# Kernel optimization log

Hardware: AMD Instinct MI355X
Metric: run time of the kernel (lower is better)

## Reference

```python
import math
import jax
import jax.numpy as jnp
from jax import lax

D_MODEL = 2048
BATCH = 8
SEQ = 2048
DEPTH = 2

FOX_HEADS = 8
FOX_HEAD_DIM = 128
FOX_WIDTH = FOX_HEADS * FOX_HEAD_DIM
SSM_WIDTH = D_MODEL - FOX_WIDTH
SSM_GROUP = 16
SSM_GROUPS = SSM_WIDTH // SSM_GROUP
SSM_STATE = 64
EVEN_IN = 3 * FOX_WIDTH + FOX_HEADS + SSM_WIDTH
FORGET_BIAS_INIT = 2.0
DT_MIN = 1e-3
DT_MAX = 1e-1
SWA_HEADS = 32
SWA_KV_HEADS = 4
SWA_HEAD_DIM = 64
SWA_GROUPS = SWA_HEADS // SWA_KV_HEADS
SWA_WINDOW = 128
ODD_IN = (SWA_HEADS + 2 * SWA_KV_HEADS) * SWA_HEAD_DIM
ROPE_DIM = SWA_HEAD_DIM // 4
ROPE_THETA = 500000.0
Q_BLOCK = 128
D_FF = 5504
CONV_WIDTH = 3
LN_EPS = 1e-5
DEEPNORM_ALPHA = (2.0 * DEPTH) ** 0.25
DEEPNORM_BETA = (8.0 * DEPTH) ** -0.25
N_EVEN = (DEPTH + 1) // 2
N_ODD = DEPTH // 2


def _layer_norm(x, g, b):
    x32 = x.astype(jnp.float32)
    mu = jnp.mean(x32, axis=-1, keepdims=True)
    var = jnp.mean(jnp.square(x32 - mu), axis=-1, keepdims=True)
    y = (x32 - mu) * lax.rsqrt(var + LN_EPS)
    return (y * g.astype(jnp.float32) + b.astype(jnp.float32)).astype(x.dtype)


def _forgetting_attention(q, k, v, f_logit):
    s_len = q.shape[1]
    dh = q.shape[-1]
    scale = 1.0 / math.sqrt(dh)
    log_f = jax.nn.log_sigmoid(f_logit.astype(jnp.float32))
    c = jnp.cumsum(log_f, axis=1).transpose(0, 2, 1)
    outs = []
    for start in range(0, s_len, Q_BLOCK):
        end = start + Q_BLOCK
        s = jnp.einsum('bqhd,bkhd->bhqk', q[:, start:end], k[:, :end]).astype(jnp.float32) * scale
        s = s + c[:, :, start:end, None] - c[:, :, None, :end]
        causal = jnp.arange(start, end)[:, None] >= jnp.arange(end)[None, :]
        s = jnp.where(causal, s, -jnp.inf)
        p = jax.nn.softmax(s, axis=-1).astype(v.dtype)
        outs.append(jnp.einsum('bhqk,bkhd->bqhd', p, v[:, :end]))
    return jnp.concatenate(outs, axis=1)


def _s5_scan(u, lam_re, lam_im, log_step, b_re, b_im, c_re, c_im, d_skip):
    u32 = u.astype(jnp.float32)
    lr = lam_re.astype(jnp.float32)
    li = lam_im.astype(jnp.float32)
    dt = jnp.exp(log_step.astype(jnp.float32))[:, None]
    mag = jnp.exp(lr * dt)
    a_re = mag * jnp.cos(li * dt)
    a_im = mag * jnp.sin(li * dt)
    den = lr * lr + li * li
    xr = a_re - 1.0
    xi = a_im
    g_re = (xr * lr + xi * li) / den
    g_im = (xi * lr - xr * li) / den
    br = b_re.astype(jnp.float32)
    bi = b_im.astype(jnp.float32)
    bb_re = g_re[..., None] * br - g_im[..., None] * bi
    bb_im = g_re[..., None] * bi + g_im[..., None] * br
    bu_re = jnp.einsum('gpc,bsgc->bsgp', bb_re, u32)
    bu_im = jnp.einsum('gpc,bsgc->bsgp', bb_im, u32)

    def combine(e1, e2):
        a1r, a1i, b1r, b1i = e1
        a2r, a2i, b2r, b2i = e2
        return (a2r * a1r - a2i * a1i,
                a2r * a1i + a2i * a1r,
                a2r * b1r - a2i * b1i + b2r,
                a2r * b1i + a2i * b1r + b2i)

    s_len = u.shape[1]
    a_re_t = jnp.broadcast_to(a_re[None, None], (1, s_len) + a_re.shape)
    a_im_t = jnp.broadcast_to(a_im[None, None], (1, s_len) + a_im.shape)
    _, _, h_re, h_im = lax.associative_scan(combine, (a_re_t, a_im_t, bu_re, bu_im), axis=1)
    y = (jnp.einsum('gcp,bsgp->bsgc', c_re.astype(jnp.float32), h_re)
         - jnp.einsum('gcp,bsgp->bsgc', c_im.astype(jnp.float32), h_im)
         + d_skip.astype(jnp.float32) * u32)
    return y.astype(u.dtype)


def _partial_rope(x, positions):
    half = ROPE_DIM // 2
    inv_freq = ROPE_THETA ** (-jnp.arange(half, dtype=jnp.float32) / half)
    ang = positions.astype(jnp.float32)[..., None] * inv_freq
    cos = jnp.cos(ang)[:, :, None, :]
    sin = jnp.sin(ang)[:, :, None, :]
    xr = x[..., :ROPE_DIM].astype(jnp.float32)
    x1 = xr[..., :half]
    x2 = xr[..., half:]
    rot = jnp.concatenate([x1 * cos - x2 * sin, x2 * cos + x1 * sin], axis=-1).astype(x.dtype)
    return jnp.concatenate([rot, x[..., ROPE_DIM:]], axis=-1)


def _sliding_window_attention(q, k, v, sinks):
    bsz, s_len, _, dh = q.shape
    nb = s_len // Q_BLOCK
    scale = 1.0 / math.sqrt(dh)
    qb = q.reshape(bsz, nb, Q_BLOCK, SWA_KV_HEADS, SWA_GROUPS, dh)
    kb = k.reshape(bsz, nb, Q_BLOCK, SWA_KV_HEADS, dh)
    vb = v.reshape(bsz, nb, Q_BLOCK, SWA_KV_HEADS, dh)
    pad = ((0, 0), (1, 0), (0, 0), (0, 0), (0, 0))
    kk = jnp.concatenate([jnp.pad(kb, pad)[:, :-1], kb], axis=2)
    vv = jnp.concatenate([jnp.pad(vb, pad)[:, :-1], vb], axis=2)
    s = jnp.einsum('bnqhgd,bnkhd->bnhgqk', qb, kk).astype(jnp.float32) * scale
    qi = jnp.arange(Q_BLOCK)[:, None]
    kj = jnp.arange(2 * Q_BLOCK)[None, :]
    rel = Q_BLOCK + qi - kj
    band = (rel >= 0) & (rel < SWA_WINDOW)
    exists = (jnp.arange(nb)[:, None, None] > 0) | (kj[None] >= Q_BLOCK)
    valid = band[None] & exists
    s = jnp.where(valid[None, :, None, None], s, -jnp.inf)
    sink = jnp.broadcast_to(
        sinks.astype(jnp.float32).reshape(SWA_KV_HEADS, SWA_GROUPS)[None, None, :, :, None, None],
        s.shape[:-1] + (1,))
    p = jax.nn.softmax(jnp.concatenate([s, sink], axis=-1), axis=-1)[..., :-1]
    o = jnp.einsum('bnhgqk,bnkhd->bnqhgd', p.astype(v.dtype), vv)
    return o.reshape(bsz, s_len, SWA_HEADS * dh)


def _even_mixer(x, w_in, b_f, lam_re, lam_im, log_step, b_re, b_im, c_re, c_im, d_skip, w_glu, w_out):
    bsz, s_len, _ = x.shape
    proj = jnp.einsum('bsd,de->bse', x, w_in)
    q, k, v, f_logit, u = jnp.split(
        proj, [FOX_WIDTH, 2 * FOX_WIDTH, 3 * FOX_WIDTH, 3 * FOX_WIDTH + FOX_HEADS], axis=-1)
    hs = (bsz, s_len, FOX_HEADS, FOX_HEAD_DIM)
    fox = _forgetting_attention(q.reshape(hs), k.reshape(hs), v.reshape(hs), f_logit + b_f)
    fox = fox.reshape(bsz, s_len, FOX_WIDTH)
    y = _s5_scan(u.reshape(bsz, s_len, SSM_GROUPS, SSM_GROUP),
                 lam_re, lam_im, log_step, b_re, b_im, c_re, c_im, d_skip)
    z = jnp.einsum('bsc,ce->bse', jax.nn.gelu(y.reshape(bsz, s_len, SSM_WIDTH)), w_glu)
    ssm = z[..., :SSM_WIDTH] * jax.nn.sigmoid(z[..., SSM_WIDTH:])
    return jnp.einsum('bsc,cd->bsd', jnp.concatenate([fox, ssm], axis=-1), w_out)


def _odd_mixer(x, positions, w_in, sinks, w_out):
    bsz, s_len, _ = x.shape
    proj = jnp.einsum('bsd,de->bse', x, w_in)
    qw = SWA_HEADS * SWA_HEAD_DIM
    kw = SWA_KV_HEADS * SWA_HEAD_DIM
    q, k, v = jnp.split(proj, [qw, qw + kw], axis=-1)
    q = _partial_rope(q.reshape(bsz, s_len, SWA_HEADS, SWA_HEAD_DIM), positions)
    k = _partial_rope(k.reshape(bsz, s_len, SWA_KV_HEADS, SWA_HEAD_DIM), positions)
    v = v.reshape(bsz, s_len, SWA_KV_HEADS, SWA_HEAD_DIM)
    o = _sliding_window_attention(q, k, v, sinks)
    return jnp.einsum('bsc,cd->bsd', o, w_out)


def _conv_ffn(x, w_up, conv_w, conv_b, w_down):
    s_len = x.shape[1]
    h = jnp.einsum('bsd,df->bsf', x, w_up)
    hp = jnp.pad(h, ((0, 0), (CONV_WIDTH - 1, 0), (0, 0)))
    h = conv_b + sum(conv_w[t] * hp[:, t:t + s_len] for t in range(CONV_WIDTH))
    gate = h[..., :D_FF]
    val = h[..., D_FF:]
    return jnp.einsum('bsf,fd->bsd', jax.nn.silu(gate) * val, w_down)


def setup_inputs(seed: int = 0) -> dict:
    key = jax.random.key(seed)
    ks = jax.random.split(key, 26)
    f32 = jnp.float32

    def nrm(k, shape, scale):
        return jax.random.normal(k, shape, f32) * scale

    x = nrm(ks[0], (BATCH, SEQ, D_MODEL), 1.0)
    offs = jax.random.randint(ks[1], (BATCH, 1), 0, 1024, dtype=jnp.int32)
    positions = (offs + jnp.arange(SEQ, dtype=jnp.int32)[None, :]).astype(jnp.int32)

    ev_w_in = nrm(ks[2], (N_EVEN, D_MODEL, EVEN_IN), D_MODEL ** -0.5)
    ev_w_in = ev_w_in.at[:, :, 2 * FOX_WIDTH:3 * FOX_WIDTH].multiply(DEEPNORM_BETA)
    ev_b_f = FORGET_BIAS_INIT + nrm(ks[3], (N_EVEN, FOX_HEADS), 0.1)
    ev_lambda_re = -0.5 + nrm(ks[4], (N_EVEN, SSM_GROUPS, SSM_STATE), 0.01)
    ev_lambda_im = (math.pi * jnp.arange(SSM_STATE, dtype=f32))[None, None, :] + nrm(
        ks[5], (N_EVEN, SSM_GROUPS, SSM_STATE), 0.01)
    ev_log_step = jax.random.uniform(ks[6], (N_EVEN, SSM_GROUPS), f32,
                                     minval=math.log(DT_MIN), maxval=math.log(DT_MAX))
    ev_ssm_b_re = nrm(ks[7], (N_EVEN, SSM_GROUPS, SSM_STATE, SSM_GROUP), (2 * SSM_GROUP) ** -0.5)
    ev_ssm_b_im = nrm(ks[8], (N_EVEN, SSM_GROUPS, SSM_STATE, SSM_GROUP), (2 * SSM_GROUP) ** -0.5)
    ev_ssm_c_re = nrm(ks[9], (N_EVEN, SSM_GROUPS, SSM_GROUP, SSM_STATE), (2 * SSM_STATE) ** -0.5)
    ev_ssm_c_im = nrm(ks[10], (N_EVEN, SSM_GROUPS, SSM_GROUP, SSM_STATE), (2 * SSM_STATE) ** -0.5)
    ev_ssm_d = nrm(ks[11], (N_EVEN, SSM_GROUPS, SSM_GROUP), 1.0)
    ev_w_glu = nrm(ks[12], (N_EVEN, SSM_WIDTH, 2 * SSM_WIDTH), SSM_WIDTH ** -0.5)
    ev_w_out = nrm(ks[13], (N_EVEN, D_MODEL, D_MODEL), D_MODEL ** -0.5 * DEEPNORM_BETA)

    od_w_in = nrm(ks[14], (N_ODD, D_MODEL, ODD_IN), D_MODEL ** -0.5)
    v_start = (SWA_HEADS + SWA_KV_HEADS) * SWA_HEAD_DIM
    od_w_in = od_w_in.at[:, :, v_start:].multiply(DEEPNORM_BETA)
    od_sinks = nrm(ks[15], (N_ODD, SWA_HEADS), 0.1)
    od_w_out = nrm(ks[16], (N_ODD, SWA_HEADS * SWA_HEAD_DIM, D_MODEL),
                   (SWA_HEADS * SWA_HEAD_DIM) ** -0.5 * DEEPNORM_BETA)

    ln_mix_g = 1.0 + nrm(ks[17], (DEPTH, D_MODEL), 0.02)
    ln_mix_b = nrm(ks[18], (DEPTH, D_MODEL), 0.02)
    ffn_w_up = nrm(ks[19], (DEPTH, D_MODEL, 2 * D_FF), D_MODEL ** -0.5)
    ffn_conv_w = nrm(ks[20], (DEPTH, CONV_WIDTH, 2 * D_FF), CONV_WIDTH ** -0.5)
    ffn_conv_b = nrm(ks[21], (DEPTH, 2 * D_FF), 0.02)
    ffn_w_down = nrm(ks[22], (DEPTH, D_FF, D_MODEL), D_FF ** -0.5 * DEEPNORM_BETA)
    ln_ffn_g = 1.0 + nrm(ks[23], (DEPTH, D_MODEL), 0.02)
    ln_ffn_b = nrm(ks[24], (DEPTH, D_MODEL), 0.02)

    return {'x': x, 'positions': positions,
            'ev_w_in': ev_w_in, 'ev_b_f': ev_b_f,
            'ev_lambda_re': ev_lambda_re, 'ev_lambda_im': ev_lambda_im, 'ev_log_step': ev_log_step,
# ... rest of the reference not shown
```

## Files before the change

### kernel.hip

```cpp
#include <hip/hip_runtime.h>
#include <hip/hip_cooperative_groups.h>
#include <cstdio>
#include <cstdint>
namespace cg = cooperative_groups;

#define LAS __attribute__((address_space(3)))
#define DEV __device__ __forceinline__
typedef unsigned short bf16_t;
typedef short bf16x8 __attribute__((ext_vector_type(8)));
typedef short s16x4 __attribute__((ext_vector_type(4)));
typedef float f32x2 __attribute__((ext_vector_type(2)));
typedef float f32x4 __attribute__((ext_vector_type(4)));
typedef float f32x16 __attribute__((ext_vector_type(16)));
typedef unsigned u32x2 __attribute__((ext_vector_type(2)));
typedef unsigned u32x4 __attribute__((ext_vector_type(4)));
typedef __bf16 bf16x2_t __attribute__((ext_vector_type(2)));
typedef LAS unsigned char* ldsp;

constexpr int MTOK = 16384, DM = 2048, SEQ = 2048, NB = 8;
constexpr int DFF = 5504, NUP = 11008;
constexpr int EVEN_IN = 4104, ODD_IN = 2560;
constexpr float LN_EPS = 1e-5f;
constexpr float ALPHA = 1.4142135623730951f;
constexpr float LOG2E = 1.4426950408889634f;
constexpr float C2_FOX = 0.12751743082459868f;
constexpr float C2_SWA = 0.18033688011112042f;

constexpr size_t MiB = 1u << 20;
constexpr size_t WS_WIN0 = 0, WS_WGLU = 16 * MiB, WS_WOUT0 = 20 * MiB, WS_WIN1 = 28 * MiB, WS_WOUT1 = 38 * MiB;
constexpr size_t WS_WUP0 = 46 * MiB, WS_WUP1 = 89 * MiB, WS_WDN0 = 132 * MiB, WS_WDN1 = 154 * MiB;
constexpr size_t WS_XB = 176 * MiB;
constexpr size_t WS_ACTR = 240 * MiB;
constexpr size_t WS_QKV = WS_ACTR, WS_Y = WS_ACTR + 128 * MiB, WS_CAT = WS_ACTR + 160 * MiB, WS_ACT = WS_ACTR;
constexpr size_t WS_LOGF = 464 * MiB;
constexpr size_t WS_RAW = 465 * MiB;
constexpr size_t WS_END = 477 * MiB;

constexpr int LDS_BYTES = 147456;
constexpr int XCH_OFF = 131072;

DEV unsigned cvtpk(float lo, float hi) { f32x2 v = {lo, hi}; bf16x2_t b = __builtin_convertvector(v, bf16x2_t); return __builtin_bit_cast(unsigned, b); }
DEV float bf2f(unsigned short h) { return __builtin_bit_cast(float, (unsigned)h << 16); }
DEV float bflo(unsigned w) { return __builtin_bit_cast(float, w << 16); }
DEV float bfhi(unsigned w) { return __builtin_bit_cast(float, w & 0xffff0000u); }
DEV float fast_exp2(float x) { return __builtin_amdgcn_exp2f(x); }
DEV float fast_rcp(float x) { return __builtin_amdgcn_rcpf(x); }
DEV float sigmoidf_(float x) { return fast_rcp(1.0f + fast_exp2(-x * LOG2E)); }
DEV float siluf_(float x) { return x * sigmoidf_(x); }
DEV float gelu_tanh(float y) { const float u = 0.7978845608028654f * (y + 0.044715f * y * y * y); return y * fast_rcp(1.0f + fast_exp2(-2.0f * LOG2E * u)); }
template <int CTRL> DEV float dppf(float v) { return __builtin_bit_cast(float, __builtin_amdgcn_update_dpp(0, __builtin_bit_cast(int, v), CTRL, 0xf, 0xf, false)); }
DEV float wave_sum(float v) {
#pragma unroll
    for (int o = 1; o < 64; o <<= 1) v += __shfl_xor(v, o);
    return v;
}
#define LDS_WAIT() asm volatile("s_waitcnt lgkmcnt(0)" ::: "memory")
DEV int opaque_tid() { int t = threadIdx.x; asm volatile("" : "+v"(t)); return t; }

namespace pg8 {
constexpr int BM = 256, BK = 64, HALF = 128, HTB = HALF * BK * 2, STAGE_BYTES = 8 * HTB, NXCD = 8, WGM = 8;
__host__ __device__ __forceinline__ int lds_byte(int r, int c) { const int st = (r >> 4) * 2 + (c >> 5), rr = r & 15, cc = c & 31, ob = rr * 64 + cc * 2; return st * 1024 + (ob ^ (((ob >> 9) & 1) << 5)); }
__host__ __device__ __forceinline__ void stage_rc(int b, int& R, int& C) { const int st = b / 1024, sb = b % 1024, swz = sb ^ (((sb >> 9) & 1) << 5); R = (st >> 1) * 16 + swz / 64; C = (st & 1) * 32 + (swz % 64) / 2; }
__host__ __device__ __forceinline__ int perm32(int rho) { const int n = rho >> 4, i = rho & 15; return 8 * (i >> 2) + 4 * n + (i & 3); }
struct Unit { int pm, pn; };
struct Gemm { const bf16_t* A; const bf16_t* Bt; int M, N, K; };
struct StaticOrder {
    int nM, nN, nwg, G, c;
    __device__ void init(int M, int N, int G_, int c_) { nM = M / BM; nN = N / BM; nwg = nM * nN; G = G_; c = c_; }
    __device__ bool next(int i, Unit& u) const {
        const long L = (long)i * G + c; if (L >= nwg) return false;
        int wgid = (int)L; { const int q = nwg / NXCD, r = nwg % NXCD, xcd = wgid % NXCD, off = wgid / NXCD; wgid = (xcd < r ? xcd * (q + 1) : r * (q + 1) + (xcd - r) * q) + off; }
        const int nig = WGM * nN, gid = wgid / nig, fm = gid * WGM, gsz = (nM - fm) < WGM ? (nM - fm) : WGM;
        u.pm = fm + ((wgid % nig) % gsz); u.pn = (wgid % nig) / gsz; return true;
    }
};
typedef f32x4 Acc[2][2][4][2];

struct EpiBf16 {
    static constexpr bool PERM = true;
    bf16_t* O; int ldc; int scale_tiles; float scale0;
    DEV void operator()(Acc& acc, const Unit& u, int wr, int wc, int fr, int fq, ldsp) const {
        const int row0 = u.pm * BM + wr * 64 + fr; const int col0 = u.pn * BM + wc * 32 + 8 * fq;
        const float sc = (u.pn < scale_tiles) ? scale0 : 1.f;
#pragma unroll
        for (int ai = 0; ai < 2; ++ai)
#pragma unroll
            for (int m = 0; m < 4; ++m) { bf16_t* rowp = O + (size_t)(row0 + ai * HALF + m * 16) * ldc + col0;
#pragma unroll
                for (int bj = 0; bj < 2; ++bj) { const f32x4 v0 = acc[ai][bj][m][0] * sc, v1 = acc[ai][bj][m][1] * sc;
                    u32x4 w; w.x = cvtpk(v0[0], v0[1]); w.y = cvtpk(v0[2], v0[3]); w.z = cvtpk(v1[0], v1[1]); w.w = cvtpk(v1[2], v1[3]);
                    *(u32x4*)(rowp + bj * HALF) = w; } }
    }
};
struct EpiGlu {
    static constexpr bool PERM = true;
    bf16_t* O; int ldc;
    DEV void operator()(Acc& acc, const Unit& u, int wr, int wc, int fr, int fq, ldsp) const {
        const int row0 = u.pm * BM + wr * 64 + fr; const int col0 = u.pn * HALF + wc * 32 + 8 * fq;
#pragma unroll
        for (int ai = 0; ai < 2; ++ai)
#pragma unroll
            for (int m = 0; m < 4; ++m) { bf16_t* rowp = O + (size_t)(row0 + ai * HALF + m * 16) * ldc + col0;
                float r[8];
#pragma unroll
                for (int n = 0; n < 2; ++n)
#pragma unroll
                    for (int i = 0; i < 4; ++i) r[4 * n + i] = acc[ai][0][m][n][i] * sigmoidf_(acc[ai][1][m][n][i]);
                u32x4 w; w.x = cvtpk(r[0], r[1]); w.y = cvtpk(r[2], r[3]); w.z = cvtpk(r[4], r[5]); w.w = cvtpk(r[6], r[7]);
                *(u32x4*)rowp = w; }
    }
};
struct EpiRes {
    static constexpr bool PERM = false;
    const float* R; float* C;
    DEV void operator()(Acc& acc, const Unit& u, int wr, int wc, int fr, int fq, ldsp) const {
        const int row0 = u.pm * BM + wr * 64 + fr, col0 = u.pn * BM + wc * 32 + 4 * fq;
#pragma unroll
        for (int ai = 0; ai < 2; ++ai)
#pragma unroll
// ... 126 lines not shown
#define PG8_SB(b, h) ((4 + (b) * 2 + (h)) * HTB)
#define PG8_STAGE(bufoff, gbase, voff) do { _Pragma("unroll") for (int _i = 0; _i < 2; ++_i) \
        __builtin_amdgcn_global_load_lds((const unsigned*)((const char*)(gbase) + (voff)[_i]), (LAS unsigned*)(lds + (bufoff) + ldsw + _i * 8192), 16, 0, 0); } while (0)
#define PG8_LDA(dst, b, h) do { _Pragma("unroll") for (int m = 0; m < 4; ++m) _Pragma("unroll") for (int k = 0; k < 2; ++k) dst[m][k] = *(const LAS bf16x8*)(lds + PG8_SA(b, h) + aoff + m * 2048 + k * 1024); } while (0)
#define PG8_LDB(dst, b, h) do { _Pragma("unroll") for (int n = 0; n < 2; ++n) _Pragma("unroll") for (int k = 0; k < 2; ++k) dst[n][k] = *(const LAS bf16x8*)(lds + PG8_SB(b, h) + boff + n * 2048 + k * 1024); } while (0)
#define PG8_MMA(ai, bj, At, Bt) do { __builtin_amdgcn_s_setprio(1); _Pragma("unroll") for (int m = 0; m < 4; ++m) _Pragma("unroll") for (int n = 0; n < 2; ++n) _Pragma("unroll") for (int k = 0; k < 2; ++k) \
        acc[ai][bj][m][n] = __builtin_amdgcn_mfma_f32_16x16x32_bf16(Bt[n][k], At[m][k], acc[ai][bj][m][n], 0, 0, 0); __builtin_amdgcn_s_setprio(0); } while (0)
#define PG8_WAIT_V(n) asm volatile("s_waitcnt vmcnt(" #n ")" ::: "memory")
#define PG8_WAIT_L(n) asm volatile("s_waitcnt lgkmcnt(" #n ")" ::: "memory")
#define PG8_BAR __builtin_amdgcn_s_barrier()
#define PG8_SCHED __builtin_amdgcn_sched_barrier(0)
    Unit cur, nxt; int ui = 0;
    if (!S.next(0, cur)) return;
    Acc acc;
#pragma unroll
    for (int a = 0; a < 2; ++a)
#pragma unroll
        for (int b = 0; b < 2; ++b)
#pragma unroll
            for (int m = 0; m < 4; ++m)
#pragma unroll
                for (int n = 0; n < 2; ++n) acc[a][b][m][n] = (f32x4){0.f, 0.f, 0.f, 0.f};
    bf16x8 At[4][2], B0[2][2], B1[2][2];
    const char* cA = (const char*)g.A + (size_t)cur.pm * tstep; const char* cB = (const char*)g.Bt + (size_t)cur.pn * tstep;
    PG8_STAGE(PG8_SB(0, 0), cB, voffB); PG8_STAGE(PG8_SB(0, 1), cB + hstep, voffB); PG8_STAGE(PG8_SA(0, 0), cA, voffA); PG8_STAGE(PG8_SA(0, 1), cA + hstep, voffA);
    if (wr == 1) PG8_BAR;
    PG8_WAIT_V(2); PG8_BAR;
    PG8_STAGE(PG8_SB(1, 0), cB + kstep, voffB); PG8_STAGE(PG8_SA(1, 0), cA + kstep, voffA); PG8_STAGE(PG8_SB(1, 1), cB + hstep + kstep, voffB);
    PG8_WAIT_V(6); PG8_BAR;
    for (;;) {
        const bool has_next = S.next(ui + 1, nxt);
        const char* nA = has_next ? (const char*)g.A + (size_t)nxt.pm * tstep : cA; const char* nB = has_next ? (const char*)g.Bt + (size_t)nxt.pn * tstep : cB;
        for (int t = 0; t < nt; t += 2) {
            const bool last = (t == nt - 2);
            const char* a1 = cA + (size_t)(t + 1) * kstep;
            const char* a2 = last ? nA : cA + (size_t)(t + 2) * kstep; const char* b2 = last ? nB : cB + (size_t)(t + 2) * kstep;
            const char* a3 = a2 + kstep; const char* b3 = b2 + kstep;
            PG8_LDB(B0, 0, 0); PG8_LDB(B1, 0, 1); PG8_SCHED; PG8_LDA(At, 0, 0); PG8_STAGE(PG8_SA(1, 1), a1 + hstep, voffA);
            PG8_WAIT_V(8); PG8_WAIT_L(0); PG8_BAR; PG8_MMA(0, 0, At, B0); PG8_MMA(0, 1, At, B1); PG8_BAR; PG8_SCHED;
            PG8_LDA(At, 0, 1); PG8_STAGE(PG8_SB(0, 0), b2, voffB); PG8_STAGE(PG8_SB(0, 1), b2 + hstep, voffB); PG8_STAGE(PG8_SA(0, 0), a2, voffA);
            PG8_WAIT_V(8); PG8_WAIT_L(0); PG8_BAR; PG8_MMA(1, 0, At, B0); PG8_MMA(1, 1, At, B1); PG8_BAR; PG8_SCHED;
            PG8_LDB(B0, 1, 0); PG8_LDB(B1, 1, 1); PG8_SCHED; PG8_LDA(At, 1, 0); PG8_STAGE(PG8_SA(0, 1), a2 + hstep, voffA);
            PG8_WAIT_V(8); PG8_WAIT_L(0); PG8_BAR; PG8_MMA(0, 0, At, B0); PG8_MMA(0, 1, At, B1); PG8_BAR; PG8_SCHED;
            PG8_LDA(At, 1, 1); PG8_STAGE(PG8_SB(1, 0), b3, voffB); PG8_STAGE(PG8_SB(1, 1), b3 + hstep, voffB); PG8_STAGE(PG8_SA(1, 0), a3, voffA);
            PG8_WAIT_V(8); PG8_WAIT_L(0); PG8_BAR; PG8_MMA(1, 0, At, B0); PG8_MMA(1, 1, At, B1); PG8_BAR; PG8_SCHED;
        }
        if (wr == 0) PG8_BAR;
        E(acc, cur, wr, wc, fr, fq, lds);
        if (!has_next) break;
#pragma unroll
        for (int a = 0; a < 2; ++a)
#pragma unroll
            for (int b = 0; b < 2; ++b)
#pragma unroll
                for (int m = 0; m < 4; ++m)
#pragma unroll
                    for (int n = 0; n < 2; ++n) acc[a][b][m][n] = (f32x4){0.f, 0.f, 0.f, 0.f};
        cur = nxt; cA = nA; cB = nB; ++ui;
        if (wr == 1) PG8_BAR;
    }
    PG8_WAIT_V(0);
    PG8_BAR;
#undef PG8_SA
#undef PG8_SB
#undef PG8_STAGE
#undef PG8_LDA
#undef PG8_LDB
#undef PG8_MMA
#undef PG8_WAIT_V
#undef PG8_WAIT_L
#undef PG8_BAR
#undef PG8_SCHED
}
}

struct Args {
    const float* x; const int* pos;
    const float *ev_w_in, *ev_b_f, *lam_re, *lam_im, *log_step, *b_re, *b_im, *c_re, *c_im, *d_skip, *w_glu, *ev_w_out;
    const float *od_w_in, *od_sinks, *od_w_out, *ln_mix_g, *ln_mix_b, *w_up, *conv_w, *conv_b, *w_down, *ln_ffn_g, *ln_ffn_b;
    float* out; unsigned char* ws;
};

DEV void transpose_item(const float* __restrict__ W, int ldw, bf16_t* WT, int K, int n_dst0, int n_src0, int k0, LAS float* scr, int lane) {
#pragma unroll 8
    for (int i = 0; i < 32; ++i) { const int kk = 2 * i + (lane >> 5); scr[kk * 33 + (lane & 31)] = W[(size_t)(k0 + kk) * ldw + n_src0 + (lane & 31)]; }
    LDS_WAIT();
    const int c = lane & 7;
#pragma unroll
    for (int j = 0; j < 4; ++j) { const int n = (lane >> 3) + 8 * j; const LAS float* s = scr + (8 * c) * 33 + n;
        u32x4 o; o.x = cvtpk(s[0 * 33], s[1 * 33]); o.y = cvtpk(s[2 * 33], s[3 * 33]); o.z = cvtpk(s[4 * 33], s[5 * 33]); o.w = cvtpk(s[6 * 33], s[7 * 33]);
        *(u32x4*)(WT + (size_t)(n_dst0 + n) * K + k0 + 8 * c) = o; }
    LDS_WAIT();
}
DEV int glu_map(int n0, int half_off) { const int j = n0 >> 8, c = n0 & 255; return c < 128 ? 128 * j + c : half_off + 128 * j + (c - 128); }

DEV void phase_prologue(const Args& a, ldsp lds, int wave, int lane, int tid, int G) {
    unsigned char* ws = a.ws;
    LAS float* scr = (LAS float*)(lds + wave * 16384);
    const int gw = blockIdx.x * 8 + wave, NGW = G * 8;
    for (int it = gw; it < 44800; it += NGW) {
        int r = it;
        if (r < 4096) { const int kb = r / 128, nb = r % 128, n0 = 32 * nb; transpose_item(a.ev_w_in, EVEN_IN, (bf16_t*)(ws + WS_WIN0), 2048, n0, n0 < 3072 ? n0 : n0 + 8, 64 * kb, scr, lane); continue; } r -= 4096;
        if (r < 1024) { const int kb = r / 64, nb = r % 64, n0 = 32 * nb; transpose_item(a.w_glu, 2048, (bf16_t*)(ws + WS_WGLU), 1024, n0, glu_map(n0, 1024), 64 * kb, scr, lane); continue; } r -= 1024;
        if (r < 2048) { const int kb = r / 64, nb = r % 64, n0 = 32 * nb; transpose_item(a.ev_w_out, 2048, (bf16_t*)(ws + WS_WOUT0), 2048, n0, n0, 64 * kb, scr, lane); continue; } r -= 2048;
        if (r < 2560) { const int kb = r / 80, nb = r % 80, n0 = 32 * nb; transpose_item(a.od_w_in, ODD_IN, (bf16_t*)(ws + WS_WIN1), 2048, n0, n0, 64 * kb, scr, lane); continue; } r -= 2560;
        if (r < 2048) { const int kb = r / 64, nb = r % 64, n0 = 32 * nb; transpose_item(a.od_w_out, 2048, (bf16_t*)(ws + WS_WOUT1), 2048, n0, n0, 64 * kb, scr, lane); continue; } r -= 2048;
        if (r < 22016) { const int layer = r / 11008, r2 = r % 11008, kb = r2 / 344, nb = r2 % 344, n0 = 32 * nb;
            transpose_item(a.w_up + (size_t)layer * 2048 * NUP, NUP, (bf16_t*)(ws + (layer ? WS_WUP1 : WS_WUP0)), 2048, n0, glu_map(n0, DFF), 64 * kb, scr, lane); continue; } r -= 22016;
        { const int layer = r / 5504, r2 = r % 5504, kb = r2 / 64, nb = r2 % 64, n0 = 32 * nb;
            transpose_item(a.w_down + (size_t)layer * DFF * 2048, 2048, (bf16_t*)(ws + (layer ? WS_WDN1 : WS_WDN0)), DFF, n0, n0, 64 * kb, scr, lane); }
    }
    __syncthreads();
    LAS float* wf = (LAS float*)lds;
    for (int idx = tid; idx < 16384; idx += 512) { const int k = idx >> 3, h = idx & 7; wf[(((k & 3) * 512 + (k >> 2)) << 3) + h] = a.ev_w_in[(size_t)k * EVEN_IN + 3072 + h]; }
    __syncthreads();
    bf16_t* XB = (bf16_t*)(ws + WS_XB); float* LOGF = (float*)(ws + WS_LOGF);
    for (int row = gw; row < MTOK; row += NGW) {
        const f32x4* xr = (const f32x4*)(a.x + (size_t)row * DM) + lane;
        float dot[8];
#pragma unroll
        for (int h = 0; h < 8; ++h) dot[h] = 0.f;
#pragma unroll 1
        for (int j = 0; j < 8; ++j) { const f32x4 v = xr[64 * j];
            u32x2 o; o.x = cvtpk(v[0], v[1]); o.y = cvtpk(v[2], v[3]);
            *((u32x2*)(XB + (size_t)row * DM) + lane + 64 * j) = o;
#pragma unroll
            for (int e = 0; e < 4; ++e) { const LAS f32x4* wp = (const LAS f32x4*)(wf + ((e * 512 + lane + 64 * j) << 3)); const f32x4 wa = wp[0], wb = wp[1];
#pragma unroll
                for (int h = 0; h < 4; ++h) { dot[h] += v[e] * wa[h]; dot[4 + h] += v[e] * wb[h]; } } }
        float mine = 0.f;
#pragma unroll
        for (int h = 0; h < 8; ++h) { const float s = wave_sum(dot[h]); mine = (lane == h) ? s : mine; }
        if (lane < 8) { const float z = mine + a.ev_b_f[lane]; const float lf = fminf(z, 0.f) - logf(1.0f + expf(-fabsf(z))); LOGF[(size_t)row * 8 + lane] = lf; }
    }
}

DEV void phase_ln(const float* src, float* dst, bf16_t* xb, const float* g, const float* bt, int wave, int lane, int G) {
    const int gw = blockIdx.x * 8 + wave, NGW = G * 8;
    for (int row = gw; row < MTOK; row += NGW) {
        const f32x4* xr = (const f32x4*)(src + (size_t)row * DM) + lane;
        f32x4 v[8]; float s = 0.f;
#pragma unroll
        for (int j = 0; j < 8; ++j) { v[j] = xr[64 * j]; s += (v[j][0] + v[j][1]) + (v[j][2] + v[j][3]); }
        const float mean = wave_sum(s) * (1.f / DM); float s2 = 0.f;
#pragma unroll
        for (int j = 0; j < 8; ++j) { v[j] = v[j] - mean; s2 += (v[j][0] * v[j][0] + v[j][1] * v[j][1]) + (v[j][2] * v[j][2] + v[j][3] * v[j][3]); }
        const float rstd = 1.f / sqrtf(wave_sum(s2) * (1.f / DM) + LN_EPS);
#pragma unroll
        for (int j = 0; j < 8; ++j) { const f32x4 gg = *((const f32x4*)g + lane + 64 * j), bb = *((const f32x4*)bt + lane + 64 * j);
            const f32x4 y = v[j] * rstd * gg + bb;
            *((f32x4*)(dst + (size_t)row * DM) + lane + 64 * j) = y;
            if (xb) { u32x2 o; o.x = cvtpk(y[0], y[1]); o.y = cvtpk(y[2], y[3]); *((u32x2*)(xb + (size_t)row * DM) + lane + 64 * j) = o; } }
    }
}

DEV void phase_fixup(const float* RAW, bf16_t* ACT, const float* cw, const float* cb, int G) {
    const int NT = G * 512;
    for (int idx = blockIdx.x * 512 + opaque_tid(); idx < 64 * 2 * (DFF / 4); idx += NT) {
        const int f = (idx % (DFF / 4)) * 4, rr = (idx / (DFF / 4)) & 1, pm = idx / (2 * (DFF / 4));
        const int nl = 256 * (f >> 7) + (f & 127);
        float res[2][4];
#pragma unroll
        for (int gv = 0; gv < 2; ++gv) {
            const int nn = nl + gv * 128, ff = f + gv * DFF;
            const f32x4 c0 = *(const f32x4*)(RAW + (size_t)(pm * 4 + 0) * NUP + nn), c1 = *(const f32x4*)(RAW + (size_t)(pm * 4 + 1) * NUP + nn);
            f32x4 p2 = {0.f, 0.f, 0.f, 0.f}, p3 = {0.f, 0.f, 0.f, 0.f};
            if (pm & 7) { p2 = *(const f32x4*)(RAW + (size_t)((pm - 1) * 4 + 2) * NUP + nn); p3 = *(const f32x4*)(RAW + (size_t)((pm - 1) * 4 + 3) * NUP + nn); }
            const f32x4 w0 = *(const f32x4*)(cw + ff), w1 = *(const f32x4*)(cw + NUP + ff), w2 = *(const f32x4*)(cw + 2 * NUP + ff), bb = *(const f32x4*)(cb + ff);
            const f32x4 hm2 = rr ? p3 : p2, hm1 = rr ? c0 : p3, h0 = rr ? c1 : c0;
#pragma unroll
            for (int i = 0; i < 4; ++i) res[gv][i] = bb[i] + w0[i] * hm2[i] + w1[i] * hm1[i] + w2[i] * h0[i];
        }
        u32x2 o; o.x = cvtpk(siluf_(res[0][0]) * res[1][0], siluf_(res[0][1]) * res[1][1]); o.y = cvtpk(siluf_(res[0][2]) * res[1][2], siluf_(res[0][3]) * res[1][3]);
        *(u32x2*)(ACT + (size_t)(pm * 256 + rr) * DFF + f) = o;
    }
}

DEV void sincos_acc(float x, float& s, float& c) {
    const float k = rintf(x * 0.6366197723675814f);
    float r = fmaf(-k, 1.5707963705062866f, x); r = fmaf(-k, -4.371139006309477e-08f, r);
    const float r2 = r * r;
    const float sp = r + r * r2 * (-1.6666667e-1f + r2 * (8.3333333e-3f + r2 * (-1.9841270e-4f + r2 * 2.7557319e-6f)));
    const float cp = 1.0f + r2 * (-0.5f + r2 * (4.1666667e-2f + r2 * (-1.3888889e-3f + r2 * (2.4801587e-5f + r2 * -2.7557319e-7f))));
    const int q = ((int)k) & 3;
    s = (q == 0) ? sp : (q == 1) ? cp : (q == 2) ? -sp : -cp;
    c = (q == 0) ? cp : (q == 1) ? -sp : (q == 2) ? -cp : sp;
}
DEV void s5_wave(const Args& a, ldsp wl, int idx, int lane) {
    const int b = idx >> 6, g = idx & 63;
    const bf16_t* QKVU = (const bf16_t*)(a.ws + WS_QKV); bf16_t* Y = (bf16_t*)(a.ws + WS_Y);
    LAS float* BU = (LAS float*)wl;
    ldsp HB = wl + 18432;
    const float dt = expf(a.log_step[g]);
    const float lr = a.lam_re[g * 64 + lane], li = a.lam_im[g * 64 + lane];
    const float mag = expf(lr * dt); float sn, cs; sincos_acc(li * dt, sn, cs);
    const float ar = mag * cs, ai = mag * sn;
    const float den = lr * lr + li * li, xr = ar - 1.0f, xi = ai;
    const float gre = (xr * lr + xi * li) / den, gim = (xi * lr - xr * li) / den;
    const int hi = lane >> 5, c31 = lane & 31;
    bf16x8 Bf[4];
#pragma unroll
    for (int nb = 0; nb < 4; ++nb) { const int p2 = 32 * (nb & 1) + c31; const float gr = __shfl(gre, p2), gi = __shfl(gim, p2);
        const float* br = a.b_re + ((size_t)(g * 64 + p2) * 16 + 8 * hi); const float* bi = a.b_im + ((size_t)(g * 64 + p2) * 16 + 8 * hi);
        float v[8];
#pragma unroll
        for (int j = 0; j < 8; ++j) v[j] = (nb >> 1) ? (gr * bi[j] + gi * br[j]) : (gr * br[j] - gi * bi[j]);
// ... 167 lines not shown
        for (int o = 1; o < 64; o <<= 1) { const float n = __shfl_up(incl, o); if (lane >= o) incl += n; }
        if (lane == 63) wt[wave] = incl;
        __syncthreads();
        float base = incl - v[3];
        for (int w = 0; w < wave; ++w) base += wt[w];
#pragma unroll
        for (int e = 0; e < 4; ++e) cs[4 * tid + e] = (base + v[e]) * LOG2E;
        __syncthreads();
    }
    fox_unit(a, lds, b, h, s, wave, lane);
    fox_unit(a, lds, b, h, 7 - s, wave, lane);
}

constexpr int SW_KP = 144, SW_VP = 192, SW_K0 = 0, SW_V0 = 256 * SW_KP;
DEV void swa_unit(const Args& a, ldsp lds, int u, int wave, int lane, int tid) {
    const bf16_t* QKV = (const bf16_t*)(a.ws + WS_QKV); bf16_t* CAT = (bf16_t*)(a.ws + WS_CAT);
    const int b = u >> 6, kvh = (u >> 4) & 3, n = u & 15, hi = lane >> 5, c31 = lane & 31;
    const size_t rowb = (size_t)b * SEQ;
    const int key0 = 128 * (n - 1);
#pragma unroll
    for (int i = 0; i < 4; ++i) { const int c = tid + 512 * i, row = c >> 3, ch = c & 7; const int key = key0 + row;
        if (key >= 0) { const bf16_t* src = QKV + (rowb + key) * ODD_IN + 2048 + kvh * 64 + ch * 8;
            *(LAS u32x4*)(lds + SW_K0 + row * SW_KP + ch * 16) = *(const u32x4*)src; *(LAS u32x4*)(lds + SW_V0 + row * SW_VP + ch * 16) = *(const u32x4*)(src + 256); } }
    __syncthreads();
    const int hq = 8 * kvh + wave;
    const float sink2 = a.od_sinks[hq] * LOG2E;
    const int i15 = lane & 15;
    const int vrd = (4 * hi + (i15 >> 2)) * SW_VP + (16 * ((lane >> 4) & 1) + 4 * (i15 & 3)) * 2;
    for (int sub = 0; sub < 4; ++sub) {
        const int ql = 128 + 32 * sub + c31;
        const size_t qrow = rowb + 128 * n + 32 * sub + c31;
        bf16x8 qf[4];
#pragma unroll
        for (int d0 = 0; d0 < 4; ++d0) qf[d0] = *(const bf16x8*)(QKV + qrow * ODD_IN + hq * 64 + 16 * d0 + 8 * hi);
        f32x16 o[2];
#pragma unroll
        for (int db = 0; db < 2; ++db)
#pragma unroll
            for (int r = 0; r < 16; ++r) o[db][r] = 0.f;
        float m = -1e30f, l = 0.f;
        const int T0 = sub >> 1;
        for (int T = T0; T < T0 + 3; ++T) {
            if (n == 0 && T < 2) continue;
            const ldsp KT = lds + SW_K0 + 64 * T * SW_KP, VT = lds + SW_V0 + 64 * T * SW_VP;
            f32x16 p0, p1;
#pragma unroll
            for (int r = 0; r < 16; ++r) { p0[r] = 0.f; p1[r] = 0.f; }
#pragma unroll
            for (int d0 = 0; d0 < 4; ++d0) {
                const bf16x8 ka = *(const LAS bf16x8*)(KT + c31 * SW_KP + (2 * d0 + hi) * 16), kb = *(const LAS bf16x8*)(KT + (32 + c31) * SW_KP + (2 * d0 + hi) * 16);
                p0 = __builtin_amdgcn_mfma_f32_32x32x16_bf16(ka, qf[d0], p0, 0, 0, 0); p1 = __builtin_amdgcn_mfma_f32_32x32x16_bf16(kb, qf[d0], p1, 0, 0, 0);
            }
#pragma unroll
            for (int r = 0; r < 16; ++r) { const int lr = 64 * T + crow(r, hi);
                if (lr > ql || lr <= ql - 128) p0[r] = -INFINITY;
                if (lr + 32 > ql || lr + 32 <= ql - 128) p1[r] = -INFINITY; }
            float alpha; bf16x8 pk[4];
            softmax_tile(p0, p1, m, l, alpha, pk);
#pragma unroll
            for (int db = 0; db < 2; ++db)
#pragma unroll
                for (int r = 0; r < 16; ++r) o[db][r] *= alpha;
#pragma unroll
            for (int db = 0; db < 2; ++db)
#pragma unroll
                for (int s = 0; s < 4; ++s) {
                    const s16x4 lo = vtr(VT + vrd + s * 16 * SW_VP + db * 64), hh = vtr(VT + vrd + (s * 16 + 8) * SW_VP + db * 64);
                    const bf16x8 vf = {lo[0], lo[1], lo[2], lo[3], hh[0], hh[1], hh[2], hh[3]};
                    o[db] = __builtin_amdgcn_mfma_f32_32x32x16_bf16(vf, pk[s], o[db], 0, 0, 0);
                }
        }
        const float M2 = fmaxf(m, sink2), f = fast_exp2(m - M2);
        const float lt = (l + __shfl_xor(l, 32)) * f + fast_exp2(sink2 - M2); const float inv = f / lt;
        bf16_t* orow = CAT + qrow * DM + hq * 64;
#pragma unroll
        for (int db = 0; db < 2; ++db)
#pragma unroll
            for (int gq = 0; gq < 4; ++gq) { u32x2 w; w.x = cvtpk(o[db][4 * gq] * inv, o[db][4 * gq + 1] * inv); w.y = cvtpk(o[db][4 * gq + 2] * inv, o[db][4 * gq + 3] * inv);
                *(u32x2*)(orow + 32 * db + 8 * gq + 4 * hi) = w; }
    }
    __syncthreads();
}

__global__ void __launch_bounds__(512, 2) fwd_megakernel(Args a) {
    extern __shared__ __attribute__((aligned(16))) unsigned char lds_raw[];
    cg::grid_group grid = cg::this_grid();
    const ldsp lds = (ldsp)lds_raw;
    const int G = gridDim.x;
    unsigned char* ws = a.ws;
    bf16_t* XB = (bf16_t*)(ws + WS_XB); bf16_t* QKV = (bf16_t*)(ws + WS_QKV); bf16_t* YB = (bf16_t*)(ws + WS_Y); bf16_t* CAT = (bf16_t*)(ws + WS_CAT); bf16_t* ACT = (bf16_t*)(ws + WS_ACT);
    float* RAW = (float*)(ws + WS_RAW);
    pg8::StaticOrder S;

    { const int tid = opaque_tid(); phase_prologue(a, lds, __builtin_amdgcn_readfirstlane(tid >> 6), tid & 63, tid, G); }
    grid.sync();
    { pg8::Gemm g{XB, (const bf16_t*)(ws + WS_WIN0), MTOK, 4096, 2048}; S.init(MTOK, 4096, G, blockIdx.x); pg8::EpiBf16 E{QKV, 4096, 4, C2_FOX}; pg8::gemm_phase(lds, g, S, E); }
    grid.sync();
    { const int tid = opaque_tid(); phase_fox_s5(a, lds, __builtin_amdgcn_readfirstlane(tid >> 6), tid & 63, tid); }
    grid.sync();
    { pg8::Gemm g{YB, (const bf16_t*)(ws + WS_WGLU), MTOK, 2048, 1024}; S.init(MTOK, 2048, G, blockIdx.x); pg8::EpiGlu E{CAT + 1024, DM}; pg8::gemm_phase(lds, g, S, E); }
    grid.sync();
    { pg8::Gemm g{CAT, (const bf16_t*)(ws + WS_WOUT0), MTOK, 2048, 2048}; S.init(MTOK, 2048, G, blockIdx.x); pg8::EpiRes E{a.x, a.out}; pg8::gemm_phase(lds, g, S, E); }
    grid.sync();
    { const int tid = opaque_tid(); phase_ln(a.out, a.out, XB, a.ln_mix_g, a.ln_mix_b, __builtin_amdgcn_readfirstlane(tid >> 6), tid & 63, G); }
    grid.sync();
    { pg8::Gemm g{XB, (const bf16_t*)(ws + WS_WUP0), MTOK, NUP, 2048}; S.init(MTOK, NUP, G, blockIdx.x); pg8::EpiUp E{ACT, RAW, a.conv_w, a.conv_b}; pg8::gemm_phase(lds, g, S, E); }
    grid.sync();
    phase_fixup(RAW, ACT, a.conv_w, a.conv_b, G);
    grid.sync();
    { pg8::Gemm g{ACT, (const bf16_t*)(ws + WS_WDN0), MTOK, 2048, DFF}; S.init(MTOK, 2048, G, blockIdx.x); pg8::EpiRes E{a.out, a.out}; pg8::gemm_phase(lds, g, S, E); }
    grid.sync();
    { const int tid = opaque_tid(); phase_ln(a.out, a.out, XB, a.ln_ffn_g, a.ln_ffn_b, __builtin_amdgcn_readfirstlane(tid >> 6), tid & 63, G); }
    grid.sync();
    { pg8::Gemm g{XB, (const bf16_t*)(ws + WS_WIN1), MTOK, ODD_IN, 2048}; S.init(MTOK, ODD_IN, G, blockIdx.x); pg8::EpiRope E{QKV, a.pos}; pg8::gemm_phase(lds, g, S, E); }
    grid.sync();
    { const int tid = opaque_tid(); for (int u = blockIdx.x; u < 512; u += G) swa_unit(a, lds, u, __builtin_amdgcn_readfirstlane(tid >> 6), tid & 63, tid); }
    grid.sync();
    { pg8::Gemm g{CAT, (const bf16_t*)(ws + WS_WOUT1), MTOK, 2048, 2048}; S.init(MTOK, 2048, G, blockIdx.x); pg8::EpiRes E{a.out, a.out}; pg8::gemm_phase(lds, g, S, E); }
    grid.sync();
    { const int tid = opaque_tid(); phase_ln(a.out, a.out, XB, a.ln_mix_g + DM, a.ln_mix_b + DM, __builtin_amdgcn_readfirstlane(tid >> 6), tid & 63, G); }
    grid.sync();
    { pg8::Gemm g{XB, (const bf16_t*)(ws + WS_WUP1), MTOK, NUP, 2048}; S.init(MTOK, NUP, G, blockIdx.x); pg8::EpiUp E{ACT, RAW, a.conv_w + 3 * NUP, a.conv_b + NUP}; pg8::gemm_phase(lds, g, S, E); }
    grid.sync();
    phase_fixup(RAW, ACT, a.conv_w + 3 * NUP, a.conv_b + NUP, G);
    grid.sync();
    { pg8::Gemm g{ACT, (const bf16_t*)(ws + WS_WDN1), MTOK, 2048, DFF}; S.init(MTOK, 2048, G, blockIdx.x); pg8::EpiRes E{a.out, a.out}; pg8::gemm_phase(lds, g, S, E); }
    grid.sync();
    { const int tid = opaque_tid(); phase_ln(a.out, a.out, nullptr, a.ln_ffn_g + DM, a.ln_ffn_b + DM, __builtin_amdgcn_readfirstlane(tid >> 6), tid & 63, G); }
}

extern "C" void kernel_launch(void* const* d_in, const int* in_sizes, int n_in, void* d_out, int out_size, void* d_ws, size_t ws_size, hipStream_t stream) {
    static int grid = 0;
    if (grid == 0) {
        if (n_in != 25 || out_size != MTOK * DM || ws_size < WS_END) { fprintf(stderr, "kernel_launch: unexpected shapes (n_in %d out %d ws %zu)\n", n_in, out_size, ws_size); grid = -1; return; }
        int dev = 0, cus = 0, per_cu = 0;
        (void)hipGetDevice(&dev); (void)hipDeviceGetAttribute(&cus, hipDeviceAttributeMultiprocessorCount, dev);
        if (hipFuncSetAttribute((const void*)fwd_megakernel, hipFuncAttributeMaxDynamicSharedMemorySize, LDS_BYTES) != hipSuccess) { fprintf(stderr, "kernel_launch: hipFuncSetAttribute failed\n"); grid = -1; return; }
        if (hipOccupancyMaxActiveBlocksPerMultiprocessor(&per_cu, (const void*)fwd_megakernel, 512, LDS_BYTES) != hipSuccess || per_cu < 1) { fprintf(stderr, "kernel_launch: occupancy query says %d blocks per CU\n", per_cu); per_cu = 1; }
        (void)hipGetLastError();
        grid = cus;
        if (grid > 256) grid = 256;
    }
    if (grid < 0) return;
    Args a{};
    a.x = (const float*)d_in[0]; a.pos = (const int*)d_in[1];
    a.ev_w_in = (const float*)d_in[2]; a.ev_b_f = (const float*)d_in[3]; a.lam_re = (const float*)d_in[4]; a.lam_im = (const float*)d_in[5]; a.log_step = (const float*)d_in[6];
    a.b_re = (const float*)d_in[7]; a.b_im = (const float*)d_in[8]; a.c_re = (const float*)d_in[9]; a.c_im = (const float*)d_in[10]; a.d_skip = (const float*)d_in[11];
    a.w_glu = (const float*)d_in[12]; a.ev_w_out = (const float*)d_in[13]; a.od_w_in = (const float*)d_in[14]; a.od_sinks = (const float*)d_in[15]; a.od_w_out = (const float*)d_in[16];
    a.ln_mix_g = (const float*)d_in[17]; a.ln_mix_b = (const float*)d_in[18]; a.w_up = (const float*)d_in[19]; a.conv_w = (const float*)d_in[20]; a.conv_b = (const float*)d_in[21];
    a.w_down = (const float*)d_in[22]; a.ln_ffn_g = (const float*)d_in[23]; a.ln_ffn_b = (const float*)d_in[24];
    a.out = (float*)d_out; a.ws = (unsigned char*)d_ws;
    void* args[] = {&a};
    hipError_t e = hipLaunchCooperativeKernel((const void*)fwd_megakernel, dim3(grid), dim3(512), args, LDS_BYTES, stream);
    if (e != hipSuccess) fprintf(stderr, "kernel_launch: cooperative launch failed: %s (grid %d)\n", hipGetErrorString(e), grid);
}
```

Baseline: 3.788 ms.

## Replace cooperative grid.sync with hierarchical per-XCD atomic barrier

Swaps the cooperative-groups grid barriers between phases for a custom two-level barrier. Blocks first synchronise within their XCD on per-XCD counters, then one representative per XCD meets at a top-level counter, which cuts cross-die atomic traffic at each barrier. The barrier state lives in workspace and is zeroed by a memset before each launch, and it includes a spin timeout escape. Separately, the prologue transpose and the x-row loads are restructured to issue all global loads before use, for more memory-level parallelism. The custom barrier depends on correct fences and on every block being co-resident, so subtle ordering bugs are a risk.

```diff
diff --git a/kernel.hip b/kernel.hip
--- a/kernel.hip
+++ b/kernel.hip
@@ -34,7 +34,9 @@
 constexpr size_t WS_QKV = WS_ACTR, WS_Y = WS_ACTR + 128 * MiB, WS_CAT = WS_ACTR + 160 * MiB, WS_ACT = WS_ACTR;
 constexpr size_t WS_LOGF = 464 * MiB;
 constexpr size_t WS_RAW = 465 * MiB;
-constexpr size_t WS_END = 477 * MiB;
+constexpr size_t WS_BAR = 477 * MiB;
+constexpr size_t WS_END = 478 * MiB;
+constexpr int MISC_OFF = 143360;
 
 constexpr int LDS_BYTES = 147456;
 constexpr int XCH_OFF = 131072;
@@ -327,8 +329,11 @@
 };
 
 DEV void transpose_item(const float* __restrict__ W, int ldw, bf16_t* WT, int K, int n_dst0, int n_src0, int k0, LAS float* scr, int lane) {
-#pragma unroll 8
-    for (int i = 0; i < 32; ++i) { const int kk = 2 * i + (lane >> 5); scr[kk * 33 + (lane & 31)] = W[(size_t)(k0 + kk) * ldw + n_src0 + (lane & 31)]; }
+    float tv[32];
+#pragma unroll
+    for (int i = 0; i < 32; ++i) { const int kk = 2 * i + (lane >> 5); tv[i] = W[(size_t)(k0 + kk) * ldw + n_src0 + (lane & 31)]; }
+#pragma unroll
+    for (int i = 0; i < 32; ++i) { const int kk = 2 * i + (lane >> 5); scr[kk * 33 + (lane & 31)] = tv[i]; }
     LDS_WAIT();
     const int c = lane & 7;
 #pragma unroll
@@ -365,8 +370,12 @@
         float dot[8];
 #pragma unroll
         for (int h = 0; h < 8; ++h) dot[h] = 0.f;
-#pragma unroll 1
-        for (int j = 0; j < 8; ++j) { const f32x4 v = xr[64 * j];
+        f32x4 xv[8];
+#pragma unroll
+        for (int j = 0; j < 8; ++j) xv[j] = xr[64 * j];
+        asm volatile("" ::: "memory");
+#pragma unroll
+        for (int j = 0; j < 8; ++j) { const f32x4 v = xv[j]; asm volatile("" ::: "memory");
             u32x2 o; o.x = cvtpk(v[0], v[1]); o.y = cvtpk(v[2], v[3]);
             *((u32x2*)(XB + (size_t)row * DM) + lane + 64 * j) = o;
 #pragma unroll
@@ -700,12 +709,76 @@
     __syncthreads();
 }
 
+#define XB_TMO      128
+#define XB_XCNT(j)  (256  + 64 * (j))
+#define XB_XSUB(j)  (1280 + 64 * (j))
+#define XB_XGEN(j)  (2304 + 64 * (j))
+#define XB_TOP      3328
+#define XB_TOPGEN   3392
+#define XCD_BAR_WORDS 3456
+#define XB_SPIN_CAP (1u << 22)
+DEV unsigned xb_ld(unsigned* p)              { return __hip_atomic_load(p, __ATOMIC_RELAXED, __HIP_MEMORY_SCOPE_AGENT); }
+DEV unsigned xb_add(unsigned* p, unsigned v) { return __hip_atomic_fetch_add(p, v, __ATOMIC_RELAXED, __HIP_MEMORY_SCOPE_AGENT); }
+DEV unsigned xb_xcc_id() { return (unsigned)__builtin_amdgcn_s_getreg((3 << 11) | 20) & 0xFu; }
+#define XB_SPIN(cond, bar) do { unsigned _sp = 0; while (cond) { __builtin_amdgcn_s_sleep(1); \
+    if ((++_sp & 255u) == 0u) { if (xb_ld(&(bar)[XB_TMO])) break; if (_sp > XB_SPIN_CAP) { atomicAdd(&(bar)[XB_TMO], 1u); break; } } } } while (0)
+struct XcdBarrier { unsigned* bar; unsigned x; volatile LAS unsigned* st; };
+DEV XcdBarrier xcd_barrier_post(unsigned* bar, volatile LAS unsigned* st, int tid) {
+    XcdBarrier b; b.bar = bar; b.x = xb_xcc_id(); b.st = st;
+    if (tid == 0) (void)xb_add(&bar[XB_XCNT(b.x)], 1u);
+    return b;
+}
+DEV void xcd_barrier_complete(unsigned* bar, unsigned x, unsigned& nloc, unsigned& nx) {
+    const unsigned G = gridDim.x * gridDim.y * gridDim.z;
+    unsigned sum, cnt, mine, sp = 0u;
+    for (;;) {
+        sum = 0u; cnt = 0u; mine = 0u;
+#pragma unroll
+        for (unsigned j = 0; j < 16; ++j) { const unsigned c = xb_ld(&bar[XB_XCNT(j)]); sum += c; cnt += (c > 0u) ? 1u : 0u; mine = (j == x) ? c : mine; }
+        if (sum == G) break;
+        __builtin_amdgcn_s_sleep(1);
+        if ((++sp & 255u) == 0u) { if (xb_ld(&bar[XB_TMO])) break; if (sp > XB_SPIN_CAP) { atomicAdd(&bar[XB_TMO], 1u); break; } }
+    }
+    nloc = mine > 0u ? mine : 1u; nx = cnt > 0u ? cnt : 1u;
+}
+DEV void xcd_barrier(const XcdBarrier& b) {
+    asm volatile("s_waitcnt vmcnt(0)" ::: "memory");
+    __syncthreads();
+    if (opaque_tid() == 0) {
+        unsigned* bar = b.bar;
+        __builtin_amdgcn_s_waitcnt(0);
+        unsigned nloc = b.st[0], nx = b.st[1];
+        if (nloc == 0u) { xcd_barrier_complete(bar, b.x, nloc, nx); b.st[0] = nloc; b.st[1] = nx; }
+        const unsigned old = xb_add(&bar[XB_XSUB(b.x)], 1u);
+        const unsigned gen = old / nloc;
+        if (old + 1u == (gen + 1u) * nloc) {
+            __builtin_amdgcn_fence(__ATOMIC_RELEASE, "agent");
+            asm volatile("s_waitcnt vmcnt(0)" ::: "memory");
+            const unsigned og = xb_add(&bar[XB_TOP], 1u);
+            const unsigned tg = og / nx;
+            if (og + 1u == (tg + 1u) * nx) xb_add(&bar[XB_TOPGEN], 1u);
+            else XB_SPIN(xb_ld(&bar[XB_TOPGEN]) == tg, bar);
+            __builtin_amdgcn_fence(__ATOMIC_ACQUIRE, "agent");
+            xb_add(&bar[XB_XGEN(b.x)], 1u);
+            asm volatile("s_waitcnt vmcnt(0)" ::: "memory");
+        } else {
+            XB_SPIN(xb_ld(&bar[XB_XGEN(b.x)]) == gen, bar);
+            __builtin_amdgcn_fence(__ATOMIC_ACQUIRE, "agent");
+            asm volatile("s_waitcnt vmcnt(0)" ::: "memory");
+        }
+    }
+    __syncthreads();
+}
+
 __global__ void __launch_bounds__(512, 2) fwd_megakernel(Args a) {
     extern __shared__ __attribute__((aligned(16))) unsigned char lds_raw[];
     cg::grid_group grid = cg::this_grid();
     const ldsp lds = (ldsp)lds_raw;
     const int G = gridDim.x;
     unsigned char* ws = a.ws;
+    { const int t0 = opaque_tid(); if (t0 < 2) ((volatile LAS unsigned*)(lds + MISC_OFF))[t0] = 0u; }
+    __syncthreads();
+    XcdBarrier xbar = xcd_barrier_post((unsigned*)(ws + WS_BAR), (volatile LAS unsigned*)(lds + MISC_OFF), opaque_tid());
     bf16_t* XB = (bf16_t*)(ws + WS_XB); bf16_t* QKV = (bf16_t*)(ws + WS_QKV); bf16_t* YB = (bf16_t*)(ws + WS_Y); bf16_t* CAT = (bf16_t*)(ws + WS_CAT); bf16_t* ACT = (bf16_t*)(ws + WS_ACT);
     float* RAW = (float*)(ws + WS_RAW);
     pg8::StaticOrder S;
@@ -713,37 +786,37 @@
     { const int tid = opaque_tid(); phase_prologue(a, lds, __builtin_amdgcn_readfirstlane(tid >> 6), tid & 63, tid, G); }
     grid.sync();
     { pg8::Gemm g{XB, (const bf16_t*)(ws + WS_WIN0), MTOK, 4096, 2048}; S.init(MTOK, 4096, G, blockIdx.x); pg8::EpiBf16 E{QKV, 4096, 4, C2_FOX}; pg8::gemm_phase(lds, g, S, E); }
-    grid.sync();
+    xcd_barrier(xbar);
     { const int tid = opaque_tid(); phase_fox_s5(a, lds, __builtin_amdgcn_readfirstlane(tid >> 6), tid & 63, tid); }
-    grid.sync();
+    xcd_barrier(xbar);
     { pg8::Gemm g{YB, (const bf16_t*)(ws + WS_WGLU), MTOK, 2048, 1024}; S.init(MTOK, 2048, G, blockIdx.x); pg8::EpiGlu E{CAT + 1024, DM}; pg8::gemm_phase(lds, g, S, E); }
-    grid.sync();
+    xcd_barrier(xbar);
     { pg8::Gemm g{CAT, (const bf16_t*)(ws + WS_WOUT0), MTOK, 2048, 2048}; S.init(MTOK, 2048, G, blockIdx.x); pg8::EpiRes E{a.x, a.out}; pg8::gemm_phase(lds, g, S, E); }
-    grid.sync();
+    xcd_barrier(xbar);
     { const int tid = opaque_tid(); phase_ln(a.out, a.out, XB, a.ln_mix_g, a.ln_mix_b, __builtin_amdgcn_readfirstlane(tid >> 6), tid & 63, G); }
-    grid.sync();
+    xcd_barrier(xbar);
     { pg8::Gemm g{XB, (const bf16_t*)(ws + WS_WUP0), MTOK, NUP, 2048}; S.init(MTOK, NUP, G, blockIdx.x); pg8::EpiUp E{ACT, RAW, a.conv_w, a.conv_b}; pg8::gemm_phase(lds, g, S, E); }
-    grid.sync();
+    xcd_barrier(xbar);
     phase_fixup(RAW, ACT, a.conv_w, a.conv_b, G);
-    grid.sync();
+    xcd_barrier(xbar);
     { pg8::Gemm g{ACT, (const bf16_t*)(ws + WS_WDN0), MTOK, 2048, DFF}; S.init(MTOK, 2048, G, blockIdx.x); pg8::EpiRes E{a.out, a.out}; pg8::gemm_phase(lds, g, S, E); }
-    grid.sync();
+    xcd_barrier(xbar);
     { const int tid = opaque_tid(); phase_ln(a.out, a.out, XB, a.ln_ffn_g, a.ln_ffn_b, __builtin_amdgcn_readfirstlane(tid >> 6), tid & 63, G); }
-    grid.sync();
+    xcd_barrier(xbar);
     { pg8::Gemm g{XB, (const bf16_t*)(ws + WS_WIN1), MTOK, ODD_IN, 2048}; S.init(MTOK, ODD_IN, G, blockIdx.x); pg8::EpiRope E{QKV, a.pos}; pg8::gemm_phase(lds, g, S, E); }
-    grid.sync();
+    xcd_barrier(xbar);
     { const int tid = opaque_tid(); for (int u = blockIdx.x; u < 512; u += G) swa_unit(a, lds, u, __builtin_amdgcn_readfirstlane(tid >> 6), tid & 63, tid); }
-    grid.sync();
+    xcd_barrier(xbar);
     { pg8::Gemm g{CAT, (const bf16_t*)(ws + WS_WOUT1), MTOK, 2048, 2048}; S.init(MTOK, 2048, G, blockIdx.x); pg8::EpiRes E{a.out, a.out}; pg8::gemm_phase(lds, g, S, E); }
-    grid.sync();
+    xcd_barrier(xbar);
     { const int tid = opaque_tid(); phase_ln(a.out, a.out, XB, a.ln_mix_g + DM, a.ln_mix_b + DM, __builtin_amdgcn_readfirstlane(tid >> 6), tid & 63, G); }
-    grid.sync();
+    xcd_barrier(xbar);
     { pg8::Gemm g{XB, (const bf16_t*)(ws + WS_WUP1), MTOK, NUP, 2048}; S.init(MTOK, NUP, G, blockIdx.x); pg8::EpiUp E{ACT, RAW, a.conv_w + 3 * NUP, a.conv_b + NUP}; pg8::gemm_phase(lds, g, S, E); }
-    grid.sync();
+    xcd_barrier(xbar);
     phase_fixup(RAW, ACT, a.conv_w + 3 * NUP, a.conv_b + NUP, G);
-    grid.sync();
+    xcd_barrier(xbar);
     { pg8::Gemm g{ACT, (const bf16_t*)(ws + WS_WDN1), MTOK, 2048, DFF}; S.init(MTOK, 2048, G, blockIdx.x); pg8::EpiRes E{a.out, a.out}; pg8::gemm_phase(lds, g, S, E); }
-    grid.sync();
+    xcd_barrier(xbar);
     { const int tid = opaque_tid(); phase_ln(a.out, a.out, nullptr, a.ln_ffn_g + DM, a.ln_ffn_b + DM, __builtin_amdgcn_readfirstlane(tid >> 6), tid & 63, G); }
 }
 
@@ -768,6 +841,7 @@
     a.ln_mix_g = (const float*)d_in[17]; a.ln_mix_b = (const float*)d_in[18]; a.w_up = (const float*)d_in[19]; a.conv_w = (const float*)d_in[20]; a.conv_b = (const float*)d_in[21];
     a.w_down = (const float*)d_in[22]; a.ln_ffn_g = (const float*)d_in[23]; a.ln_ffn_b = (const float*)d_in[24];
     a.out = (float*)d_out; a.ws = (unsigned char*)d_ws;
+    (void)hipMemsetAsync((char*)d_ws + WS_BAR, 0, XCD_BAR_WORDS * 4, stream);
     void* args[] = {&a};
     hipError_t e = hipLaunchCooperativeKernel((const void*)fwd_megakernel, dim3(grid), dim3(512), args, LDS_BYTES, stream);
     if (e != hipSuccess) fprintf(stderr, "kernel_launch: cooperative launch failed: %s (grid %d)\n", hipGetErrorString(e), grid);
```

After: 3.463 ms. 8.6% less time.
